# Kernel optimization log

Measured on AMD Instinct MI355X. Metric: run time of the kernel, lower is better.

Reference implementation:

```python
import math
import numpy as np
import jax, jax.numpy as jnp
from jax import lax

D_MODEL = 2048
BATCH = 2
SEQ = 4096
DEPTH = 2

HEAD_DIM = 128
ROPE_THETA = 500000.0
ROPE_FRACTION_DIV = 4
Q_BLK = 128
NEG = -1e30
FORCE = 1e6

A_HEADS = 8
A_LATENT = 512
IDX_HEADS = 16
IDX_DIM = 64
DSA_TOPK = 256

B_HEADS = 8
B_KV_GROUPS = 2
B_HPG = B_HEADS // B_KV_GROUPS
CMP_LEN = 32
CMP_STRIDE = 16
SLC_LEN = 64
SLC_TOPN = 16
WIN_LEN = 512

C_HEADS = 4
C_DIM = 128

BRANCH_W = A_HEADS * HEAD_DIM
N_BRANCH = 3

D_FF = int(math.ceil(8 * D_MODEL / 3 / 256)) * 256

ALPHA = (2 * DEPTH) ** 0.25
BETA = (8 * DEPTH) ** -0.25

A_Q_W = A_HEADS * HEAD_DIM
IDX_Q_W = IDX_HEADS * IDX_DIM
B_Q_W = B_HEADS * HEAD_DIM
B_KV_W = 3 * 2 * B_KV_GROUPS * HEAD_DIM
B_GATE_W = 3 * B_HEADS
C_QK_W = C_HEADS * 2 * C_DIM
C_V_W = C_HEADS * 2 * C_DIM
MERGE_GATE_W = N_BRANCH * D_MODEL
IN_SPLITS = (A_Q_W, A_LATENT, IDX_Q_W, IDX_DIM, IDX_HEADS,
             B_Q_W, B_KV_W, B_GATE_W,
             C_QK_W, C_QK_W, C_V_W,
             MERGE_GATE_W)
N_IN = sum(IN_SPLITS)
IN_OFFSETS = tuple(int(o) for o in np.cumsum(IN_SPLITS)[:-1])


f32 = jnp.float32


def layer_norm(x, g=None, b=None, eps=1e-5):
    xf = x.astype(f32)
    mu = xf.mean(-1, keepdims=True)
    var = jnp.mean(jnp.square(xf - mu), -1, keepdims=True)
    y = (xf - mu) * lax.rsqrt(var + eps)
    if g is not None:
        y = y * g.astype(f32) + b.astype(f32)
    return y.astype(x.dtype)


def rms_norm(x, g, eps=1e-6):
    xf = x.astype(f32)
    y = xf * lax.rsqrt(jnp.mean(jnp.square(xf), -1, keepdims=True) + eps)
    return (y * g.astype(f32)).astype(x.dtype)


def partial_rope(x, pos):
    d = x.shape[-1]
    r = d // ROPE_FRACTION_DIV
    half = r // 2
    inv = ROPE_THETA ** (-(jnp.arange(half, dtype=f32) * 2.0) / r)
    ang = pos.astype(f32)[:, None] * inv[None, :]
    cos = jnp.cos(ang)[:, None, :]
    sin = jnp.sin(ang)[:, None, :]
    x1 = x[..., :half].astype(f32)
    x2 = x[..., half:r].astype(f32)
    rot = jnp.concatenate([x1 * cos - x2 * sin, x2 * cos + x1 * sin], -1).astype(x.dtype)
    return jnp.concatenate([rot, x[..., r:]], -1)


def masked_softmax(s, mask):
    s = jnp.where(mask, s.astype(f32), NEG)
    s = s - s.max(-1, keepdims=True)
    p = jnp.exp(s) * mask
    return p / jnp.maximum(p.sum(-1, keepdims=True), 1e-30)


def sweep_query_blocks(block_fn, L):
    out = lax.map(block_fn, jnp.arange(L // Q_BLK))
    n, B, q, w = out.shape
    return out.transpose(1, 0, 2, 3).reshape(B, n * q, w)


def dsa_attention(q, k, v, iq, ik, iw):
    B, L = q.shape[:2]
    k_sel = min(DSA_TOPK, L // 4)
    scale = HEAD_DIM ** -0.5
    idx_scale = IDX_DIM ** -0.5
    key_pos = jnp.arange(L)
    gather = jax.vmap(lambda arr, ii: arr[ii])

    def block(j):
        t = j * Q_BLK + jnp.arange(Q_BLK)
        qb = lax.dynamic_slice_in_dim(q, j * Q_BLK, Q_BLK, 1)
        iqb = lax.dynamic_slice_in_dim(iq, j * Q_BLK, Q_BLK, 1)
        iwb = lax.dynamic_slice_in_dim(iw, j * Q_BLK, Q_BLK, 1)
        rel = jax.nn.relu(jnp.einsum('bqhd,bsd->bqhs', iqb, ik) * idx_scale)
        score = jnp.einsum('bqh,bqhs->bqs', iwb, rel).astype(f32)
        causal = key_pos[None, :] <= t[:, None]
        score = jnp.where(causal, score, NEG)
        _, idx = lax.top_k(score, k_sel)
        valid = idx <= t[None, :, None]
        kg = gather(k, idx)
        vg = gather(v, idx)
        s = jnp.einsum('bqhd,bqkhd->bhqk', qb, kg) * scale
        p = masked_softmax(s, valid[:, None])
        o = jnp.einsum('bhqk,bqkhd->bqhd', p, vg)
        return o.reshape(B, Q_BLK, A_HEADS * HEAD_DIM)

    return sweep_query_blocks(block, L)


def nsa_attention(q, k, v, gate_logits, cmp_w1, cmp_w2, cmp_pe):
    B, L = q.shape[:2]
    G, D = B_KV_GROUPS, HEAD_DIM
    scale = D ** -0.5
    n_cmp = (L - CMP_LEN) // CMP_STRIDE + 1
    starts = np.arange(n_cmp) * CMP_STRIDE
    tok = starts[:, None] + np.arange(CMP_LEN)[None, :]
    cmp_end = jnp.asarray(starts + CMP_LEN - 1)

    def compress(xs, w1, w2, pe):
        blk = xs[:, tok] + pe[None, None, :, None, :]
        blk = blk.transpose(0, 1, 3, 2, 4).reshape(B, n_cmp, G, CMP_LEN * D)
        return jax.nn.silu(blk @ w1) @ w2

    kc = compress(k[:, :, 0], cmp_w1[0], cmp_w2[0], cmp_pe[0])
    vc = compress(v[:, :, 0], cmp_w1[1], cmp_w2[1], cmp_pe[1])
    n_slc = L // SLC_LEN
    n_sel = min(SLC_TOPN, n_slc)
    slc_start = np.arange(n_slc) * SLC_LEN
    cover = jnp.asarray(((starts[:, None] < slc_start[None, :] + SLC_LEN)
                         & (starts[:, None] + CMP_LEN > slc_start[None, :])).astype(np.float32))
    ks_blk = k[:, :, 1].reshape(B, n_slc, SLC_LEN, G, D).transpose(0, 3, 1, 2, 4)
    vs_blk = v[:, :, 1].reshape(B, n_slc, SLC_LEN, G, D).transpose(0, 3, 1, 2, 4)
    gather2 = jax.vmap(jax.vmap(lambda blocks, ii: blocks[ii]))
    blk_id = jnp.arange(n_slc)
    pad = ((0, 0), (WIN_LEN, 0), (0, 0), (0, 0))
    kw_pad = jnp.pad(k[:, :, 2], pad)
    vw_pad = jnp.pad(v[:, :, 2], pad)
    gates = jax.nn.sigmoid(gate_logits.astype(f32))

    def block(j):
        t = j * Q_BLK + jnp.arange(Q_BLK)
        qb = lax.dynamic_slice_in_dim(q, j * Q_BLK, Q_BLK, 1).reshape(B, Q_BLK, G, B_HPG, D)
        gb = lax.dynamic_slice_in_dim(gates, j * Q_BLK, Q_BLK, 1).reshape(B, Q_BLK, G, B_HPG, 3)
        s = jnp.einsum('bqghd,bngd->bghqn', qb, kc) * scale
        p_cmp = masked_softmax(s, cmp_end[None, :] <= t[:, None])
        o_cmp = jnp.einsum('bghqn,bngd->bqghd', p_cmp, vc)
        imp = jnp.einsum('bghqn,nm->bgqm', p_cmp, cover)
        cur = t // SLC_LEN
        forced = ((blk_id[None, :] == 0) | (blk_id[None, :] == cur[:, None])
                  | (blk_id[None, :] == cur[:, None] - 1))
        admissible = blk_id[None, :] <= cur[:, None]
        imp = jnp.where(forced, FORCE, jnp.where(admissible, imp, NEG))
        _, sel = lax.top_k(imp, n_sel)
        kg = gather2(ks_blk, sel).reshape(B, G, Q_BLK, n_sel * SLC_LEN, D)
        vg = gather2(vs_blk, sel).reshape(B, G, Q_BLK, n_sel * SLC_LEN, D)
        tok_pos = sel[..., None] * SLC_LEN + jnp.arange(SLC_LEN)
        m_slc = (tok_pos <= t[None, None, :, None, None]).reshape(B, G, 1, Q_BLK, n_sel * SLC_LEN)
        s = jnp.einsum('bqghd,bgqxd->bghqx', qb, kg) * scale
        p = masked_softmax(s, m_slc)
        o_slc = jnp.einsum('bghqx,bgqxd->bqghd', p, vg)
        kw = lax.dynamic_slice_in_dim(kw_pad, j * Q_BLK, WIN_LEN + Q_BLK, 1)
        vw = lax.dynamic_slice_in_dim(vw_pad, j * Q_BLK, WIN_LEN + Q_BLK, 1)
        s_pos = j * Q_BLK - WIN_LEN + jnp.arange(WIN_LEN + Q_BLK)
        diff = t[:, None] - s_pos[None, :]
        m_win = (s_pos[None, :] >= 0) & (diff >= 0) & (diff < WIN_LEN)
        s = jnp.einsum('bqghd,bkgd->bghqk', qb, kw) * scale
        p = masked_softmax(s, m_win)
        o_win = jnp.einsum('bghqk,bkgd->bqghd', p, vw)
        o = gb[..., 0:1] * o_cmp + gb[..., 1:2] * o_slc + gb[..., 2:3] * o_win
        return o.reshape(B, Q_BLK, B_HEADS * D)

    return sweep_query_blocks(block, L)


def diff_attention(q, k, v, lam, subln_g, lam_init):
    B, L = q.shape[:2]
    scale = C_DIM ** -0.5
    lamf = lam.astype(f32)
    lam_val = (jnp.exp(jnp.sum(lamf[0] * lamf[1])) - jnp.exp(jnp.sum(lamf[2] * lamf[3])) + lam_init)
    key_pos = jnp.arange(L)

    def block(j):
        t = j * Q_BLK + jnp.arange(Q_BLK)
        qb = lax.dynamic_slice_in_dim(q, j * Q_BLK, Q_BLK, 1)
        s = jnp.einsum('bqhmd,bkhmd->bmhqk', qb, k) * scale
        p = masked_softmax(s, key_pos[None, :] <= t[:, None])
        attn = p[:, 0] - lam_val * p[:, 1]
        o = jnp.einsum('bhqk,bkhe->bqhe', attn, v)
        o = rms_norm(o, subln_g) * (1.0 - lam_init)
        return o.reshape(B, Q_BLK, C_HEADS * 2 * C_DIM)

    return sweep_query_blocks(block, L)


def token_mixing(u, w_in, a_lat_g, a_up, cmp_w1, cmp_w2, cmp_pe, lam, c_subln_g, w_br, w_o, lam_init):
    B, L, _ = u.shape
    pos = jnp.arange(L)
    h = u @ w_in
    aq, alat, iq, ik, iw, bq, bkv, bg, cq, ck, cv, gl = jnp.split(h, list(IN_OFFSETS), axis=-1)
    aq = partial_rope(aq.reshape(B, L, A_HEADS, HEAD_DIM), pos)
    akv = (rms_norm(alat, a_lat_g) @ a_up).reshape(B, L, 2, A_HEADS, HEAD_DIM)
    ak = partial_rope(akv[:, :, 0], pos)
    av = akv[:, :, 1]
    iq = partial_rope(iq.reshape(B, L, IDX_HEADS, IDX_DIM), pos)
    ik = partial_rope(layer_norm(ik)[:, :, None, :], pos)[:, :, 0]
    iw = iw * (IDX_HEADS ** -0.5)
    ya = dsa_attention(aq, ak, av, iq, ik, iw)
    bq = partial_rope(bq.reshape(B, L, B_HEADS, HEAD_DIM), pos)
    bkv = bkv.reshape(B, L, 3, 2, B_KV_GROUPS, HEAD_DIM)
    bk = partial_rope(bkv[:, :, :, 0].reshape(B, L, 3 * B_KV_GROUPS, HEAD_DIM), pos)
    bk = bk.reshape(B, L, 3, B_KV_GROUPS, HEAD_DIM)
    bv = bkv[:, :, :, 1]
    yb = nsa_attention(bq, bk, bv, bg.reshape(B, L, B_HEADS, 3), cmp_w1, cmp_w2, cmp_pe)
    cq = partial_rope(cq.reshape(B, L, C_HEADS * 2, C_DIM), pos).reshape(B, L, C_HEADS, 2, C_DIM)
    ck = partial_rope(ck.reshape(B, L, C_HEADS * 2, C_DIM), pos).reshape(B, L, C_HEADS, 2, C_DIM)
    cv = cv.reshape(B, L, C_HEADS, 2 * C_DIM)
    yc = diff_attention(cq, ck, cv, lam, c_subln_g, lam_init)
    y = jnp.stack([ya, yb, yc])
    br = jnp.einsum('rbse,red->rbsd', y, w_br)
    g = jax.nn.sigmoid(gl.astype(f32)).reshape(B, L, N_BRANCH, D_MODEL)
    merged = jnp.einsum('bsrd,rbsd->bsd', g, br)
    return merged @ w_o


def setup_inputs(seed: int = 0) -> dict:
    key = jax.random.key(seed)
    ks = jax.random.split(key, 18)

    def nrm(k, shape, s):
        return jax.random.normal(k, shape, f32) * s

    return {
        'x': nrm(ks[0], (BATCH, SEQ, D_MODEL), 1.0),
# ... rest of the reference not shown
```

## Files before the change

### kernel.hip

```cpp
#include <hip/hip_runtime.h>
#include <hip/hip_cooperative_groups.h>
#include <cstdio>
#include <cstdint>
namespace cg = cooperative_groups;

#define DI __device__ __forceinline__
#define LAS __attribute__((address_space(3)))
typedef unsigned short bf16_t;
typedef short bf16x8 __attribute__((ext_vector_type(8)));
typedef short s16x4 __attribute__((ext_vector_type(4)));
typedef float f32x4 __attribute__((ext_vector_type(4)));
typedef float f32x16 __attribute__((ext_vector_type(16)));
typedef unsigned u32x4 __attribute__((ext_vector_type(4)));
typedef unsigned u32x2 __attribute__((ext_vector_type(2)));
typedef unsigned long long u64;

constexpr int T = 8192, SL = 4096, DM = 2048, NPHYS = 14336, DFF = 5632, NIN = 14440;
constexpr int H_AQ = 0, H_ALAT = 1024, H_IQ = 1536, H_BQ = 2560, H_BKV = 3584, H_CQ = 5120, H_CK = 6144, H_GL = 8192;
constexpr float ALPHA = 1.4142135623730951f;
constexpr float C2 = 0.08838834764831845f * 1.4426950408889634f;
constexpr int NTHR = 512;
constexpr int LDS_BYTES = 147456, SLOT_OFF = 145408, XST_OFF = 146432, PD_OFF = 73728;

constexpr size_t al256(size_t x) { return (x + 255) & ~(size_t)255; }
// ... 14 lines not shown
constexpr size_t O_OC = O_S + (size_t)T * 2048 * 4;
constexpr size_t O_TMP = O_S;
constexpr size_t O_Z = O_OC;
constexpr size_t O_XBUF = O_S + (size_t)T * 4096 * 4;
constexpr size_t O_UBUF = O_XBUF + (size_t)T * DM * 4;
constexpr size_t O_AVT = O_UBUF + (size_t)T * DM * 2;
constexpr size_t O_BVT = O_AVT + (size_t)2 * 8 * 128 * 4096 * 2;
constexpr size_t O_CVT = O_BVT + (size_t)2 * 2 * 2 * 128 * 4096 * 2;
constexpr size_t O_AK = O_CVT + (size_t)2 * 4 * 256 * 4096 * 2;
constexpr size_t O_MISC = O_AK + (size_t)T * 1024 * 2;
constexpr size_t O_IKN = O_MISC + (size_t)T * 128 * 4;
constexpr size_t O_IWF = O_IKN + (size_t)T * 64 * 2;
constexpr size_t O_BG = O_IWF + (size_t)T * 16 * 4;
constexpr size_t O_SROW = O_BG + (size_t)T * 24 * 4;
constexpr size_t O_BLK = O_SROW + (size_t)T * 4;
constexpr size_t O_CPART = O_BLK + (size_t)2048 * 4096 * 2;
constexpr size_t O_KC = O_CPART + (size_t)8 * 2048 * 256 * 4;
constexpr size_t O_VCT = O_KC + (size_t)2 * 2 * 256 * 128 * 2;
constexpr size_t O_BITS = O_VCT + (size_t)2 * 2 * 128 * 256 * 2;
constexpr size_t O_SEL = O_BITS + (size_t)T * 64 * 8;
constexpr size_t O_ML = O_SEL + (size_t)2 * 2 * 4096 * 8;
constexpr size_t O_YA = O_ML + (size_t)2 * 8 * 4096 * 2 * 4;
constexpr size_t O_YB = O_YA + (size_t)T * 1024 * 2;
constexpr size_t O_YC = O_YB + (size_t)T * 1024 * 2;
constexpr size_t O_OCMP = O_YC + (size_t)T * 1024 * 2;
constexpr size_t O_OWIN = O_OCMP + (size_t)T * 1024 * 2;
constexpr size_t O_MERG = O_OWIN + (size_t)T * 1024 * 2;
constexpr size_t O_MODP = O_MERG + (size_t)T * DM * 2;
constexpr size_t O_MOD = O_MODP + (size_t)8 * 2 * 2 * 12288 * 4;
constexpr size_t O_ROPA = O_MOD + (size_t)2 * 2 * 12288 * 4;
constexpr size_t O_ROPI = O_ROPA + (size_t)4096 * 32 * 4;
constexpr size_t O_SCAL = O_ROPI + (size_t)4096 * 16 * 4;
constexpr size_t O_CTR = O_SCAL + 256;
constexpr size_t O_SC = O_CTR + 256;
constexpr size_t O_LNC = O_SC + 512;
constexpr size_t O_LNS = O_LNC + 1024;
constexpr size_t O_BAR = O_LNS + (size_t)2 * 32 * 256 * 16 * 4;
constexpr size_t WS_TOTAL = O_BAR + 3456 * 4;

struct Params {
  const float *x, *c, *w_ada, *b_ada, *w_in, *a_lat_g, *a_up, *cmp_w1, *cmp_w2, *cmp_pe, *lam, *subln_g, *w_br, *w_o, *w_f1, *w_f2, *ln_g, *ln_b;
  float* out;
  unsigned char* ws;
};

DI unsigned cvtpk(float lo, float hi) { unsigned r; asm volatile("v_cvt_pk_bf16_f32 %0, %1, %2" : "=v"(r) : "v"(lo), "v"(hi)); return r; }
DI float bf2f(bf16_t b) { return __uint_as_float(((unsigned)b) << 16); }
DI bf16_t f2bf(float f) { return (bf16_t)(cvtpk(f, 0.f) & 0xffffu); }
DI float wsum(float v) { for (int o = 32; o; o >>= 1) v += __shfl_xor(v, o); return v; }
DI float sigm(float x) { return __builtin_amdgcn_rcpf(1.f + __expf(-x)); }
DI float silu(float x) { return x * __builtin_amdgcn_rcpf(1.f + __expf(-x)); }
DI int crow(int r, int hi) { return (r & 3) + 8 * (r >> 2) + 4 * hi; }
DI float vmin_raw(float a, float b) { float r; asm("v_min_f32_e32 %0, %1, %2" : "=v"(r) : "v"(a), "v"(b)); return r; }
DI int ltid() { int t = threadIdx.x; asm volatile("" : "+v"(t)); return t; }
DI int lbid() { int b = blockIdx.x; asm volatile("" : "+s"(b)); return b; }
#define PHASE_VARS const int tid = ltid(), bid = lbid(), nblk = gridDim.x, gtid = bid * NTHR + tid, gthreads = nblk * NTHR, lane = tid & 63, wid = tid >> 6, gw = bid * 8 + wid, nw = nblk * 8; (void)gtid; (void)gthreads; (void)lane; (void)wid; (void)gw; (void)nw;

struct MapId { int off; DI int operator()(int n) const { return n + off; } };
struct MapIn { DI int operator()(int n) const {
    if (n < 2560) return n;
    if (n < 5120) return n + 80;
    return n + 104; } };
struct MapMisc { DI int operator()(int n) const { return n < 80 ? 2560 + n : (n < 104 ? 5200 + (n - 80) : -1); } };
struct MapF1 { DI int operator()(int n) const { const int q = n >> 5, r = n & 31; return r < 16 ? q * 16 + r : DFF + q * 16 + (r - 16); } };

template <class Map>
DI void conv_T(bf16_t* __restrict__ dst, const float* __restrict__ src, int K, int ldsrc, int nphys, Map map, const float* __restrict__ kscale, float* tile) {
  const int tid = ltid(), ntn = nphys >> 6, ntiles = (K >> 6) * ntn;
// ... 41 lines not shown
    if (gam) {
      float s = 0; for (int i = 0; i < 8; ++i) s += v[i][0] + v[i][1] + v[i][2] + v[i][3];
      const float mu = wsum(s) * (1.f / DM);
      float q = 0; for (int i = 0; i < 8; ++i) for (int j = 0; j < 4; ++j) { const float d = v[i][j] - mu; q += d * d; }
      const float rstd = rsqrtf(wsum(q) * (1.f / DM) + 1e-5f);
#pragma unroll
      for (int i = 0; i < 8; ++i) { const f32x4 g = *(const f32x4*)(gam + i * 256 + lane * 4), b = *(const f32x4*)(bet + i * 256 + lane * 4);
        for (int j = 0; j < 4; ++j) v[i][j] = (v[i][j] - mu) * rstd * g[j] + b[j];
        *(f32x4*)(xout + (size_t)row * DM + i * 256 + lane * 4) = v[i]; }
    }
    if (uout) {
      const float* mb = modl + (row >> 12) * 12288;
      float s = 0; for (int i = 0; i < 8; ++i) s += v[i][0] + v[i][1] + v[i][2] + v[i][3];
      const float mu = wsum(s) * (1.f / DM);
      float q = 0; for (int i = 0; i < 8; ++i) for (int j = 0; j < 4; ++j) { const float d = v[i][j] - mu; q += d * d; }
      const float rstd = rsqrtf(wsum(q) * (1.f / DM) + 1e-5f);
#pragma unroll
      for (int i = 0; i < 8; ++i) { const int c = i * 256 + lane * 4;
        const f32x4 sc = *(const f32x4*)(mb + sc_idx * 2048 + c), sh = *(const f32x4*)(mb + sh_idx * 2048 + c);
        float o[4]; for (int j = 0; j < 4; ++j) o[j] = (v[i][j] - mu) * rstd * (1.f + sc[j]) + sh[j];
        u32x2 w = {cvtpk(o[0], o[1]), cvtpk(o[2], o[3])};
        *(u32x2*)(uout + (size_t)row * DM + c) = w; }
    }
  }
}

constexpr int BM = 256, BK = 64, HALF = 128, HTB = HALF * BK * 2, NXCD = 8, WGM = 8;
DI int lds_byte(int r, int c) { const int st = (r >> 4) * 2 + (c >> 5), rr = r & 15, cc = c & 31, ob = rr * 64 + cc * 2; return st * 1024 + (ob ^ (((ob >> 9) & 1) << 5)); }
DI void stage_rc(int b, int& R, int& C) { const int st = b / 1024, sb = b % 1024, swz = sb ^ (((sb >> 9) & 1) << 5); R = (st >> 1) * 16 + swz / 64; C = (st & 1) * 32 + (swz % 64) / 2; }
DI int perm32(int rho) { const int n = rho >> 4, i = rho & 15; return 8 * (i >> 2) + 4 * n + (i & 3); }
struct Unit { int pm, pn; };
struct Gemm { const bf16_t* A; const bf16_t* Bt; int M, N, K, lda, ldb; };
struct Sched {
  int nM, nN, nwg, G, c;
  DI void init(int M, int N, int G_, int c_) { nM = M / BM; nN = N / BM; nwg = nM * nN; G = G_; c = c_; }
  DI bool next(int i, Unit& u) const {
    const long L = (long)i * G + c; if (L >= nwg) return false;
    int wgid = (int)L; { const int q = nwg / NXCD, r = nwg % NXCD, xcd = wgid % NXCD, off = wgid / NXCD; wgid = (xcd < r ? xcd * (q + 1) : r * (q + 1) + (xcd - r) * q) + off; }
    const int nig = WGM * nN, gid = wgid / nig, fm = gid * WGM, gsz = (nM - fm) < WGM ? (nM - fm) : WGM;
    u.pm = fm + ((wgid % nig) % gsz); u.pn = (wgid % nig) / gsz; return true;
  }
};

template <class Epi>
DI void gemm_phase(LAS unsigned char* lds, const Gemm g, const Sched& S, const Epi& E) {
  const int tid = ltid(), wid = __builtin_amdgcn_readfirstlane(tid >> 6), lane = tid & 63, wr = wid >> 2, wc = wid & 3, fr = lane & 15, fq = lane >> 4;
  const int K = g.K, nt = K / BK;
  unsigned voffA[2], voffB[2];
#pragma unroll
  for (int i = 0; i < 2; ++i) { int R, C; stage_rc(tid * 16 + i * 8192, R, C); const int Rb = Epi::PERM ? ((R & ~31) + perm32(R & 31)) : R;
    voffA[i] = (unsigned)(R * g.lda + C) * 2u; voffB[i] = (unsigned)(Rb * g.ldb + C) * 2u; }
  const size_t kstep = (size_t)(BK * 2);
  const size_t hstepA = (size_t)HALF * g.lda * 2, hstepB = (size_t)HALF * g.ldb * 2;
  const size_t tstepA = 2 * hstepA, tstepB = 2 * hstepB;
  const unsigned ldsw = (unsigned)wid * 1024u;
  const int aoff = lds_byte(wr * 64 + fr, fq * 8), boff = lds_byte(wc * 32 + fr, fq * 8);
#define PG8_SA(b, h) (((b) * 2 + (h)) * HTB)
#define PG8_SB(b, h) ((4 + (b) * 2 + (h)) * HTB)
#define PG8_STAGE(bufoff, gbase, voff) do { _Pragma("unroll") for (int _i = 0; _i < 2; ++_i) \
        __builtin_amdgcn_global_load_lds((const unsigned*)((const char*)(gbase) + (voff)[_i]), (LAS unsigned*)(lds + (bufoff) + ldsw + _i * 8192), 16, 0, 0); } while (0)
#define PG8_LDA(dst, b, h) do { _Pragma("unroll") for (int m = 0; m < 4; ++m) _Pragma("unroll") for (int k = 0; k < 2; ++k) dst[m][k] = *(const LAS bf16x8*)(lds + PG8_SA(b, h) + aoff + m * 2048 + k * 1024); } while (0)
#define PG8_LDB(dst, b, h) do { _Pragma("unroll") for (int n = 0; n < 2; ++n) _Pragma("unroll") for (int k = 0; k < 2; ++k) dst[n][k] = *(const LAS bf16x8*)(lds + PG8_SB(b, h) + boff + n * 2048 + k * 1024); } while (0)
#define PG8_MMA(ai, bj, At, Bt) do { __builtin_amdgcn_s_setprio(1); _Pragma("unroll") for (int m = 0; m < 4; ++m) _Pragma("unroll") for (int n = 0; n < 2; ++n) _Pragma("unroll") for (int k = 0; k < 2; ++k) \
        acc[ai][bj][m][n] = __builtin_amdgcn_mfma_f32_16x16x32_bf16(Bt[n][k], At[m][k], acc[ai][bj][m][n], 0, 0, 0); __builtin_amdgcn_s_setprio(0); } while (0)
#define PG8_WAIT_V(n) asm volatile("s_waitcnt vmcnt(" #n ")" ::: "memory")
#define PG8_WAIT_L(n) asm volatile("s_waitcnt lgkmcnt(" #n ")" ::: "memory")
#define PG8_BAR __builtin_amdgcn_s_barrier()
#define PG8_SCHED __builtin_amdgcn_sched_barrier(0)
  Unit cur, nxt; int ui = 0;
  if (!S.next(0, cur)) return;
  f32x4 acc[2][2][4][2];
#pragma unroll
  for (int a = 0; a < 2; ++a)
// ... 129 lines not shown
  }
};

struct EpiF32 {
  static constexpr bool PERM = false, AFTER_DRAIN = false;
  float* C; int ldc;
  DI void operator()(const AccT& acc, const Unit& u, int wr, int wc, int fr, int fq) const {
#pragma unroll
    for (int ai = 0; ai < 2; ++ai)
#pragma unroll
      for (int m = 0; m < 4; ++m) { float* rowp = C + (size_t)(u.pm * BM + ai * HALF + wr * 64 + m * 16 + fr) * ldc + u.pn * BM + wc * 32 + 4 * fq;
#pragma unroll
        for (int bj = 0; bj < 2; ++bj)
#pragma unroll
          for (int n = 0; n < 2; ++n) *(f32x4*)(rowp + bj * HALF + n * 16) = acc[ai][bj][m][n]; }
  }
};

struct EpiHalfF32 {
  static constexpr bool PERM = false, AFTER_DRAIN = false;
  float* C;
  DI void operator()(const AccT& acc, const Unit& u, int wr, int wc, int fr, int fq) const {
#pragma unroll
    for (int ai = 0; ai < 2; ++ai)
#pragma unroll
      for (int m = 0; m < 4; ++m) { float* rowp = C + (size_t)(u.pm * BM + ai * HALF + wr * 64 + m * 16 + fr) * 128 + wc * 32 + 4 * fq;
#pragma unroll
        for (int n = 0; n < 2; ++n) *(f32x4*)(rowp + n * 16) = acc[ai][0][m][n]; }
  }
};

struct EpiGate {
  static constexpr bool PERM = true, AFTER_DRAIN = false;
  const bf16_t* h; float* tmp; bf16_t* merged; int r;
  DI void operator()(const AccT& acc, const Unit& u, int wr, int wc, int fr, int fq) const {
#pragma unroll
    for (int ai = 0; ai < 2; ++ai)
#pragma unroll
      for (int m = 0; m < 4; ++m) {
        const int row = u.pm * BM + ai * HALF + wr * 64 + m * 16 + fr;
#pragma unroll
        for (int bj = 0; bj < 2; ++bj) {
          const int c8 = u.pn * BM + bj * HALF + wc * 32 + 8 * fq;
          const bf16x8 gt = *(const bf16x8*)(h + (size_t)row * NPHYS + H_GL + r * 2048 + c8);
          bf16_t* mp = merged + (size_t)row * DM + c8;
          f32x4 a0 = acc[ai][bj][m][0], a1 = acc[ai][bj][m][1];
#pragma unroll
          for (int j = 0; j < 4; ++j) { a0[j] *= bf2f((bf16_t)gt[j]); a1[j] *= bf2f((bf16_t)gt[4 + j]); }
          if (r > 0) { const bf16x8 pv = *(const bf16x8*)mp;
#pragma unroll
            for (int j = 0; j < 4; ++j) { a0[j] += bf2f((bf16_t)pv[j]); a1[j] += bf2f((bf16_t)pv[4 + j]); } }
          { u32x4 w = {cvtpk(a0[0], a0[1]), cvtpk(a0[2], a0[3]), cvtpk(a1[0], a1[1]), cvtpk(a1[2], a1[3])}; *(u32x4*)mp = w; }
        }
      }
  }
};

struct EpiRes {
  static constexpr bool PERM = false, AFTER_DRAIN = false;
  const float* xin; const float* gv  ; float* z;
  DI void operator()(const AccT& acc, const Unit& u, int wr, int wc, int fr, int fq) const {
#pragma unroll
    for (int ai = 0; ai < 2; ++ai)
#pragma unroll
      for (int m = 0; m < 4; ++m) {
        const int row = u.pm * BM + ai * HALF + wr * 64 + m * 16 + fr, b = row >> 12;
#pragma unroll
        for (int bj = 0; bj < 2; ++bj)
#pragma unroll
          for (int n = 0; n < 2; ++n) { const int c = u.pn * BM + bj * HALF + wc * 32 + n * 16 + 4 * fq;
            const f32x4 xv = *(const f32x4*)(xin + (size_t)row * DM + c), g = *(const f32x4*)(gv + b * 12288 + c);
            f32x4 o; for (int j = 0; j < 4; ++j) o[j] = ALPHA * xv[j] + g[j] * acc[ai][bj][m][n][j];
            *(f32x4*)(z + (size_t)row * DM + c) = o; }
      }
  }
};
// ... 582 lines not shown
      __builtin_amdgcn_fence(__ATOMIC_ACQUIRE, "agent");
      xb_add(&bar[XB_XGEN(bx)], 1u);
      asm volatile("s_waitcnt vmcnt(0)" ::: "memory");
    } else {
      XB_SPIN(xb_ld(&bar[XB_XGEN(bx)]) == gen, bar);
      __builtin_amdgcn_fence(__ATOMIC_ACQUIRE, "agent");
      asm volatile("s_waitcnt vmcnt(0)" ::: "memory");
    }
  }
  __syncthreads();
}

__global__ void __launch_bounds__(NTHR) fwd_megakernel(Params p) {
  extern __shared__ __attribute__((aligned(16))) unsigned char shm[];
  cg::grid_group grid = cg::this_grid();
  LAS unsigned char* ldsl = (LAS unsigned char*)shm;
  unsigned char* lds = shm;
  unsigned char* ws = p.ws;

  bf16_t* hbuf = (bf16_t*)(ws + O_H);
  float* modp = (float*)(ws + O_MODP);
  float* mod = (float*)(ws + O_MOD);
  float* ropeA = (float*)(ws + O_ROPA);
  float* ropeI = (float*)(ws + O_ROPI);
  float* scal = (float*)(ws + O_SCAL);
  unsigned* ctr = (unsigned*)(ws + O_CTR);
  bf16_t* ubuf = (bf16_t*)(ws + O_UBUF);
  float* xbuf = (float*)(ws + O_XBUF);
  int* slot = (int*)(lds + SLOT_OFF);

  { PHASE_VARS
  if (bid == 0) {
    if (tid < 16) ctr[tid] = 0u;
    if (tid < 128) ((unsigned*)(ws + O_SC))[tid] = 0u;
    if (tid < 256) ((unsigned*)(ws + O_LNC))[tid] = 0u;
    for (int i = tid; i < XCD_BAR_WORDS; i += NTHR) ((unsigned*)(ws + O_BAR))[i] = 0u;
    if (tid < 2) { const float* lm = p.lam + tid * 4 * 128; float s0 = 0, s1 = 0; for (int i = 0; i < 128; ++i) { s0 += lm[i] * lm[128 + i]; s1 += lm[256 + i] * lm[384 + i]; }
      const float lam_init = 0.8f - 0.6f * expf(-0.3f * (float)tid);
      scal[tid * 2] = expf(s0) - expf(s1) + lam_init; scal[tid * 2 + 1] = 1.f - lam_init; }
  }
  for (int i = gtid; i < 4096 * 24; i += gthreads) {
    const int pos = i / 24, f = i % 24;
    float inv; if (f < 16) inv = powf(500000.f, -((float)f * 2.f) / 32.f); else inv = powf(500000.f, -((float)(f - 16) * 2.f) / 16.f);
    const float ang = (float)pos * inv;
    const double kk = rint((double)ang * 0.15915494309189535); const float red = (float)((double)ang - kk * 6.283185307179586);
    const float cs = cosf(red), sn = sinf(red);
    if (f < 16) { ropeA[pos * 32 + f] = cs; ropeA[pos * 32 + 16 + f] = sn; } else { ropeI[pos * 16 + (f - 16)] = cs; ropeI[pos * 16 + 8 + (f - 16)] = sn; }
  }
  float* csl = (float*)lds;
  for (int i = tid; i < 4096; i += NTHR) csl[i] = silu(p.c[i]);
  __syncthreads();
  for (int i = gtid; i < 8 * 2 * 12288; i += gthreads) {
    const int col = i % 12288, l = (i / 12288) & 1, kc = i / (2 * 12288);
    const float* w = p.w_ada + (size_t)l * 2048 * 12288 + (size_t)(kc * 256) * 12288 + col;
    float a0 = 0, a1 = 0;
#pragma unroll 8
    for (int k = 0; k < 256; ++k) { const float wv = w[(size_t)k * 12288]; a0 += csl[kc * 256 + k] * wv; a1 += csl[2048 + kc * 256 + k] * wv; }
    modp[((size_t)(kc * 2 + l) * 2 + 0) * 12288 + col] = a0; modp[((size_t)(kc * 2 + l) * 2 + 1) * 12288 + col] = a1;
  }
  __syncthreads();
  }
  convert_layer(p, 0, (float*)lds);
  grid.sync();
  volatile LAS unsigned* xst = (volatile LAS unsigned*)(ldsl + XST_OFF);
  if (threadIdx.x == 0) { xst[0] = 0u; xst[1] = 0u; }
  __syncthreads();
  XcdBarrier xb = xcd_barrier_post((unsigned*)(ws + O_BAR), xst);
// ... 68 lines not shown
        __builtin_amdgcn_fence(__ATOMIC_ACQUIRE, "agent"); asm volatile("s_waitcnt vmcnt(0)" ::: "memory"); }
      __syncthreads(); }
    { PHASE_VARS const float* cpart = (const float*)(ws + O_CPART); bf16_t* kc_ = (bf16_t*)(ws + O_KC); bf16_t* vct = (bf16_t*)(ws + O_VCT);
      float* hid = (float*)lds; float* red = (float*)lds + 128;
      for (int row = bid; row < 2048; row += nblk) {
        const int kv = row >> 10, rr = row & 1023, b = rr >> 9, n = (rr & 511) >> 1, g = rr & 1;
        __syncthreads();
        if (tid < 128) { float s = 0; for (int k = 0; k < 8; ++k) s += cpart[((size_t)k * 2048 + row) * 256 + kv * 128 + tid]; hid[tid] = silu(s); }
        __syncthreads();
        { const int cp = tid & 127, part = tid >> 7; const float* w2 = p.cmp_w2 + (size_t)(l * 2 + kv) * 128 * 128;
          float s = 0; for (int c = part * 32; c < part * 32 + 32; ++c) s += hid[c] * w2[c * 128 + cp];
          red[part * 128 + cp] = s; }
        __syncthreads();
        if (tid < 128) { const float s = red[tid] + red[128 + tid] + red[256 + tid] + red[384 + tid];
          if (kv == 0) kc_[(size_t)((b * 2 + g) * 256 + n) * 128 + tid] = f2bf(s); else vct[(size_t)((b * 2 + g) * 128 + tid) * 256 + n] = f2bf(s); }
      }
    }
    xcd_barrier(xb);
    { PHASE_VARS float* pcmp = (float*)(ws + O_PCMP); float* ml = (float*)(ws + O_ML);
      for (;;) {
        const int it = fetch_item(ctr + l * 4 + 1, slot);
        if (it >= 256) break;
        f32x16 o[4]; float mo, lo;
        const int r32 = lane & 31, hi = lane >> 5;
        const int qb = 15 - it / 16, r = it % 16, b = r >> 3, hh = r & 7, g = hh >> 2, rowg0 = b * SL + qb * 256;
        attn_core_skew<M_CMP>(ldsl, hbuf + (size_t)rowg0 * NPHYS + H_BQ + hh * 128, NPHYS, (const bf16_t*)(ws + O_KC) + (size_t)((b * 2 + g) * 256) * 128, 128,
                         (const bf16_t*)(ws + O_VCT) + (size_t)((b * 2 + g) * 128) * 256, 256, qb * 256, 0, 4, nullptr,
                         pcmp + ((size_t)(b * 8 + hh) * SL + qb * 256) * 256, o, mo, lo);
        store_o_bf16(ldsl, (bf16_t*)(ws + O_OCMP), rowg0, hh * 128, o);
        if (hi == 0) { float* mp = ml + ((size_t)(b * 8 + hh) * SL + qb * 256 + wid * 32 + r32) * 2; mp[0] = mo; mp[1] = lo; }
      }
    }
    xcd_barrier(xb);
    { PHASE_VARS const u64* sel = (const u64*)(ws + O_SEL); const float* bgt = (const float*)(ws + O_BG); const u64* bits = (const u64*)(ws + O_BITS);
      unsigned* scnt = (unsigned*)(ws + O_SC) + l * 64;
      for (;;) {
        const int it0 = fetch_item(ctr + l * 4 + 2, slot);
        if (it0 >= 1088) break;
        if (it0 < 64) {
          const int b = it0 >> 5, g = (it0 >> 4) & 1, qb = 15 - (it0 & 15);
          const float* pcmp = (const float*)(ws + O_PCMP); const float* ml = (const float*)(ws + O_ML); u64* selw_ = (u64*)(ws + O_SEL);
          for (int qq = 0; qq < 32; ++qq) {
            const int t = qb * 256 + wid * 32 + qq, m = lane, tc = t >= 31 ? ((t - 31) >> 4) : -1;
            float imp = 0.f;
            for (int hh = 0; hh < 4; ++hh) { const size_t rb = (size_t)(b * 8 + g * 4 + hh) * SL + t; const float* base = pcmp + rb * 256;
              const float mm = ml[rb * 2], ll = ml[rb * 2 + 1]; const float inv = ll > 0.f ? 1.f / ll : 0.f;
              const float NI = -__builtin_inff();
              const f32x4 s4 = 4 * m <= tc ? *(const f32x4*)(base + 4 * m) : (f32x4){NI, NI, NI, NI}; const float sm1 = (m > 0 && 4 * m - 1 <= tc) ? base[4 * m - 1] : NI;
              float ps = __builtin_amdgcn_exp2f((sm1 - mm) * C2);
              for (int j = 0; j < 4; ++j) ps += __builtin_amdgcn_exp2f((s4[j] - mm) * C2);
              imp += ps * inv; }
            const int cur = t >> 6;
            const bool forced = (m == 0) | (m == cur) | (m == cur - 1), adm = m <= cur;
            const float v = forced ? 1e6f : (adm ? imp : -1e30f);
            int rank = 0;
#pragma unroll
            for (int jj = 0; jj < 64; ++jj) { const float vj = __int_as_float(__builtin_amdgcn_readlane(__float_as_int(v), jj)); rank += (vj > v || (vj == v && jj < m)) ? 1 : 0; }
            const u64 w = __ballot(rank < 16);
            if (lane == 0) selw_[(size_t)(b * 2 + g) * SL + t] = w;
          }
          asm volatile("s_waitcnt vmcnt(0)" ::: "memory"); __syncthreads();
          if (ltid() == 0) { __builtin_amdgcn_fence(__ATOMIC_RELEASE, "agent"); asm volatile("s_waitcnt vmcnt(0)" ::: "memory");
            __hip_atomic_fetch_add(scnt + (b * 2 + g) * 16 + qb, 1u, __ATOMIC_RELAXED, __HIP_MEMORY_SCOPE_AGENT); }
          continue;
        }
        int it;
        if (it0 < 576) { const int j = it0 - 64; it = (j >> 5) * 48 + (j & 31); }
        else if (it0 < 832) { const int j = it0 - 576; it = (j >> 4) * 48 + 32 + (j & 15); }
        else it = 768 + (it0 - 832);
        f32x16 o[4]; float mo, lo;
        const int r32 = lane & 31, hi = lane >> 5;
        if (it >= 768) {
          const int i2 = it - 768, qb = 15 - i2 / 16, r = i2 % 16, b = r >> 3, hh = r & 7, g = hh >> 2, rowg0 = b * SL + qb * 256;
          const int jlo = 4 * qb - 8 > 0 ? 4 * qb - 8 : 0;
          attn_core_skew<M_WINDOW>(ldsl, hbuf + (size_t)rowg0 * NPHYS + H_BQ + hh * 128, NPHYS, hbuf + (size_t)(b * SL) * NPHYS + H_BKV + (8 + g) * 128, NPHYS,
                              (const bf16_t*)(ws + O_BVT) + (size_t)(((b * 2 + 1) * 2 + g) * 128) * SL, SL, qb * 256, jlo, 4 * qb + 4, nullptr, nullptr, o, mo, lo);
          store_o_bf16(ldsl, (bf16_t*)(ws + O_OWIN), rowg0, hh * 128, o);
          continue;
        }
        const int qb = 15 - it / 48, r = it % 48;
        if (r < 16) {
          f32x16 o8[8];
          const int b = r >> 3, vh = r & 7, head = vh >> 1, mp = vh & 1, rowg0 = b * SL + qb * 256;
          attn_core<M_CAUSAL, 256>(ldsl, hbuf + (size_t)rowg0 * NPHYS + H_CQ + (head * 2 + mp) * 128, NPHYS, hbuf + (size_t)(b * SL) * NPHYS + H_CK + (head * 2 + mp) * 128, NPHYS,
                              (const bf16_t*)(ws + O_CVT) + (size_t)((b * 4 + head) * 256) * SL, SL, qb * 256, 0, 4 * qb + 4, nullptr, nullptr, o8, mo, lo);
          __syncthreads();
          { const int t2 = ltid(), l2 = t2 & 63, w2 = t2 >> 6, r2_ = l2 & 31, h2 = l2 >> 5;
            LAS unsigned char* pw = ldsl + w2 * 17408;
#pragma unroll
            for (int rr = 0; rr < 16; ++rr)
#pragma unroll
              for (int d = 0; d < 8; ++d) *(LAS bf16_t*)(pw + ((rr & 3) + 8 * (rr >> 2) + 4 * h2) * 544 + (d * 32 + r2_) * 2) = f2bf(o8[d][rr]);
            asm volatile("s_waitcnt lgkmcnt(0)" ::: "memory");
            bf16_t* ocp = (bf16_t*)(ws + O_OC) + (size_t)(rowg0 + w2 * 32) * 2048 + head * 512 + mp * 256;
#pragma unroll
            for (int i = 0; i < 16; ++i) { const int c = i * 64 + l2, row = c >> 5, c16 = c & 31;
              *(u32x4*)(ocp + (size_t)row * 2048 + c16 * 8) = *(const LAS u32x4*)(pw + row * 544 + c16 * 16); }
            asm volatile("s_waitcnt lgkmcnt(0)" ::: "memory"); }
        } else if (r < 32) {
          const int r2 = r - 16, b = r2 >> 3, hh = r2 & 7, rowg0 = b * SL + qb * 256;
          attn_core_skew<M_BITS>(ldsl, hbuf + (size_t)rowg0 * NPHYS + H_AQ + hh * 128, NPHYS, (const bf16_t*)(ws + O_AK) + (size_t)(b * SL) * 1024 + hh * 128, 1024,
                            (const bf16_t*)(ws + O_AVT) + (size_t)((b * 8 + hh) * 128) * SL, SL, qb * 256, 0, 4 * qb + 4, bits + (size_t)rowg0 * 64, nullptr, o, mo, lo);
          store_o_bf16(ldsl, (bf16_t*)(ws + O_YA), rowg0, hh * 128, o);
        } else {
          const int r2 = r - 32, b = r2 >> 3, hh = r2 & 7, g = hh >> 2, rowg0 = b * SL + qb * 256;
          if (ltid() == 0) { unsigned sp_ = 0; while (__hip_atomic_load(scnt + (b * 2 + g) * 16 + qb, __ATOMIC_RELAXED, __HIP_MEMORY_SCOPE_AGENT) < 1u) { __builtin_amdgcn_s_sleep(1); if (++sp_ > (1u << 24)) break; }
            __builtin_amdgcn_fence(__ATOMIC_ACQUIRE, "agent"); asm volatile("s_waitcnt vmcnt(0)" ::: "memory"); }
          __syncthreads();
          attn_core_skew<M_SLC>(ldsl, hbuf + (size_t)rowg0 * NPHYS + H_BQ + hh * 128, NPHYS, hbuf + (size_t)(b * SL) * NPHYS + H_BKV + (4 + g) * 128, NPHYS,
                           (const bf16_t*)(ws + O_BVT) + (size_t)(((b * 2 + 0) * 2 + g) * 128) * SL, SL, qb * 256, 0, 4 * qb + 4, sel + (size_t)(b * 2 + g) * SL + qb * 256, nullptr, o, mo, lo);
          store_o_bf16(ldsl, (bf16_t*)(ws + O_YB), rowg0, hh * 128, o);
        }
      }
      (void)bgt;
    }
    xcd_barrier(xb);
    { PHASE_VARS const bf16_t* ocmp = (const bf16_t*)(ws + O_OCMP); const bf16_t* owin = (const bf16_t*)(ws + O_OWIN); bf16_t* yb = (bf16_t*)(ws + O_YB); const float* bgt = (const float*)(ws + O_BG);
      for (int row = gw; row < T; row += nw) {
#pragma unroll
        for (int hq = 0; hq < 2; ++hq) { const int c0 = hq * 512 + lane * 8, hh = c0 >> 7; const float* gp = bgt + (size_t)row * 24 + hh * 3; const float g0 = gp[0], g1 = gp[1], g2 = gp[2];
          const size_t rw = (size_t)row * 1024 + c0;
          const bf16x8 a = *(const bf16x8*)(ocmp + rw), b8 = *(const bf16x8*)(yb + rw), c8 = *(const bf16x8*)(owin + rw);
          float v[8]; for (int q = 0; q < 8; ++q) v[q] = g0 * bf2f((bf16_t)a[q]) + g1 * bf2f((bf16_t)b8[q]) + g2 * bf2f((bf16_t)c8[q]);
          *(u32x4*)(yb + rw) = (u32x4){cvtpk(v[0], v[1]), cvtpk(v[2], v[3]), cvtpk(v[4], v[5]), cvtpk(v[6], v[7])}; }
      }
    }
    { PHASE_VARS const bf16_t* oc = (const bf16_t*)(ws + O_OC); bf16_t* yc = (bf16_t*)(ws + O_YC);
      const float lamv = scal[l * 2], omli = scal[l * 2 + 1];
      for (int it = gw; it < T * 4; it += nw) {
        const int row = it >> 2, head = it & 3;
        const s16x4 a = *(const s16x4*)(oc + (size_t)row * 2048 + head * 512 + lane * 4), b4 = *(const s16x4*)(oc + (size_t)row * 2048 + head * 512 + 256 + lane * 4);
        float v[4], s = 0; for (int j = 0; j < 4; ++j) { v[j] = bf2f((bf16_t)a[j]) - lamv * bf2f((bf16_t)b4[j]); s += v[j] * v[j]; }
        const float rs = rsqrtf(wsum(s) * (1.f / 256.f) + 1e-6f);
        const f32x4 gg = *(const f32x4*)(p.subln_g + l * 256 + lane * 4);
        float o4[4]; for (int j = 0; j < 4; ++j) o4[j] = v[j] * rs * gg[j] * omli;
        *(u32x2*)(yc + (size_t)row * 1024 + head * 256 + lane * 4) = (u32x2){cvtpk(o4[0], o4[1]), cvtpk(o4[2], o4[3])};
      }
    }
    xcd_barrier(xb);
    for (int r = 0; r < 3; ++r) { PHASE_VARS
      const bf16_t* yr = (const bf16_t*)(ws + (r == 0 ? O_YA : (r == 1 ? O_YB : O_YC)));
      Gemm g{yr, (const bf16_t*)(ws + O_WBR) + (size_t)r * 2048 * 1024, T, 2048, 1024, 1024, 1024}; Sched S; S.init(T, 2048, nblk, bid);
      EpiGate E{hbuf, (float*)(ws + O_TMP), (bf16_t*)(ws + O_MERG), r};
      gemm_phase(ldsl, g, S, E);
    }
    xcd_barrier(xb);
    { PHASE_VARS Gemm g{(const bf16_t*)(ws + O_MERG), (const bf16_t*)(ws + O_WO), T, 2048, 2048, 2048, 2048}; Sched S; S.init(T, 2048, nblk, bid);
      EpiLnFused E{xin, modl + 2 * 2048, p.ln_g + (size_t)(l * 2 + 0) * 2048, p.ln_b + (size_t)(l * 2 + 0) * 2048, (float*)(ws + O_X1), modl, 3, 4, ubuf,
                   (float*)(ws + O_LNS), (unsigned*)(ws + O_LNC) + (l * 2 + 0) * 64};
      gemm_phase(ldsl, g, S, E); }
    xcd_barrier(xb);
    { PHASE_VARS Gemm g{ubuf, (const bf16_t*)(ws + O_WF1), T, 2 * DFF, 2048, 2048, 2048}; Sched S; S.init(T, 2 * DFF, nblk, bid);
      EpiSwiglu E{(bf16_t*)(ws + O_HID)};
      gemm_phase(ldsl, g, S, E); }
    xcd_barrier(xb);
    { PHASE_VARS Gemm g{(const bf16_t*)(ws + O_HID), (const bf16_t*)(ws + O_WF2), T, 2048, DFF, DFF, DFF}; Sched S; S.init(T, 2048, nblk, bid);
      EpiLnFused E{(const float*)(ws + O_X1), modl + 5 * 2048, p.ln_g + (size_t)(l * 2 + 1) * 2048, p.ln_b + (size_t)(l * 2 + 1) * 2048, xnext, mod + 2 * 12288, 0, 1, l == 0 ? ubuf : nullptr,
                   (float*)(ws + O_LNS), (unsigned*)(ws + O_LNC) + (l * 2 + 1) * 64};
      gemm_phase(ldsl, g, S, E); }
    if (l == 0) { xcd_barrier(xb); convert_layer(p, 1, (float*)lds); xcd_barrier(xb); }
  }
}

extern "C" void kernel_launch(void* const* d_in, const int* in_sizes, int n_in, void* d_out, int out_size, void* d_ws, size_t ws_size, hipStream_t stream) {
  (void)in_sizes; (void)n_in; (void)out_size;
  static int grid_blocks = 0;
  if (!grid_blocks) {
    hipError_t e = hipFuncSetAttribute((const void*)fwd_megakernel, hipFuncAttributeMaxDynamicSharedMemorySize, LDS_BYTES);
    if (e != hipSuccess) fprintf(stderr, "hipFuncSetAttribute failed: %s\n", hipGetErrorString(e));
    int dev = 0, cus = 0, per_cu = 0;
    hipGetDevice(&dev);
    hipDeviceGetAttribute(&cus, hipDeviceAttributeMultiprocessorCount, dev);
    hipOccupancyMaxActiveBlocksPerMultiprocessor(&per_cu, fwd_megakernel, NTHR, LDS_BYTES);
    if (per_cu < 1) per_cu = 1;
    grid_blocks = cus;
    if (ws_size < WS_TOTAL) fprintf(stderr, "workspace too small: %zu < %zu\n", ws_size, (size_t)WS_TOTAL);
// ... 12 lines not shown
```

Before: 4.384 ms.

## Split NSA selection into its own phase and stream branch GEMMs per tile

```diff
diff --git a/kernel.hip b/kernel.hip
--- a/kernel.hip
+++ b/kernel.hip
@@ -70,8 +70,7 @@
 constexpr size_t O_ROPI = O_ROPA + (size_t)4096 * 32 * 4;
 constexpr size_t O_SCAL = O_ROPI + (size_t)4096 * 16 * 4;
 constexpr size_t O_CTR = O_SCAL + 256;
-constexpr size_t O_SC = O_CTR + 256;
-constexpr size_t O_LNC = O_SC + 512;
+constexpr size_t O_LNC = O_CTR + 256;
 constexpr size_t O_LNS = O_LNC + 1024;
 constexpr size_t O_BAR = O_LNS + (size_t)2 * 32 * 256 * 16 * 4;
 constexpr size_t WS_TOTAL = O_BAR + 3456 * 4;
@@ -179,13 +178,17 @@
 struct Unit { int pm, pn; };
 struct Gemm { const bf16_t* A; const bf16_t* Bt; int M, N, K, lda, ldb; };
 struct Sched {
-  int nM, nN, nwg, G, c;
-  DI void init(int M, int N, int G_, int c_) { nM = M / BM; nN = N / BM; nwg = nM * nN; G = G_; c = c_; }
+  int nM, nN, nwg, G, c, strm;
+  DI void init(int M, int N, int G_, int c_) { nM = M / BM; nN = N / BM; nwg = nM * nN; G = G_; c = c_; strm = 0; }
+  DI void tile_of(int wgid, Unit& u) const {
+    { const int q = nwg / NXCD, r = nwg % NXCD, xcd = wgid % NXCD, off = wgid / NXCD; wgid = (xcd < r ? xcd * (q + 1) : r * (q + 1) + (xcd - r) * q) + off; }
+    const int nig = WGM * nN, gid = wgid / nig, fm = gid * WGM, gsz = (nM - fm) < WGM ? (nM - fm) : WGM;
+    u.pm = fm + ((wgid % nig) % gsz); u.pn = (wgid % nig) / gsz;
+  }
   DI bool next(int i, Unit& u) const {
+    if (strm) { if (i >= strm || c >= nwg) return false; tile_of(c, u); u.pm += nM * i; u.pn += nN * i; return true; }
     const long L = (long)i * G + c; if (L >= nwg) return false;
-    int wgid = (int)L; { const int q = nwg / NXCD, r = nwg % NXCD, xcd = wgid % NXCD, off = wgid / NXCD; wgid = (xcd < r ? xcd * (q + 1) : r * (q + 1) + (xcd - r) * q) + off; }
-    const int nig = WGM * nN, gid = wgid / nig, fm = gid * WGM, gsz = (nM - fm) < WGM ? (nM - fm) : WGM;
-    u.pm = fm + ((wgid % nig) % gsz); u.pn = (wgid % nig) / gsz; return true;
+    tile_of((int)L, u); return true;
   }
 };
 
@@ -381,16 +384,17 @@
 
 struct EpiGate {
   static constexpr bool PERM = true, AFTER_DRAIN = false;
-  const bf16_t* h; float* tmp; bf16_t* merged; int r;
+  const bf16_t* h; float* tmp; bf16_t* merged;
   DI void operator()(const AccT& acc, const Unit& u, int wr, int wc, int fr, int fq) const {
 #pragma unroll
     for (int ai = 0; ai < 2; ++ai)
 #pragma unroll
       for (int m = 0; m < 4; ++m) {
-        const int row = u.pm * BM + ai * HALF + wr * 64 + m * 16 + fr;
+        const int r = u.pm >> 5;
+        const int row = (u.pm & 31) * BM + ai * HALF + wr * 64 + m * 16 + fr;
 #pragma unroll
         for (int bj = 0; bj < 2; ++bj) {
-          const int c8 = u.pn * BM + bj * HALF + wc * 32 + 8 * fq;
+          const int c8 = (u.pn & 7) * BM + bj * HALF + wc * 32 + 8 * fq;
           const bf16x8 gt = *(const bf16x8*)(h + (size_t)row * NPHYS + H_GL + r * 2048 + c8);
           bf16_t* mp = merged + (size_t)row * DM + c8;
           f32x4 a0 = acc[ai][bj][m][0], a1 = acc[ai][bj][m][1];
@@ -1039,7 +1043,6 @@
   { PHASE_VARS
   if (bid == 0) {
     if (tid < 16) ctr[tid] = 0u;
-    if (tid < 128) ((unsigned*)(ws + O_SC))[tid] = 0u;
     if (tid < 256) ((unsigned*)(ws + O_LNC))[tid] = 0u;
     for (int i = tid; i < XCD_BAR_WORDS; i += NTHR) ((unsigned*)(ws + O_BAR))[i] = 0u;
     if (tid < 2) { const float* lm = p.lam + tid * 4 * 128; float s0 = 0, s1 = 0; for (int i = 0; i < 128; ++i) { s0 += lm[i] * lm[128 + i]; s1 += lm[256 + i] * lm[384 + i]; }
@@ -1174,42 +1177,32 @@
       }
     }
     xcd_barrier(xb);
+    { PHASE_VARS const float* pcmp = (const float*)(ws + O_PCMP); const float* ml = (const float*)(ws + O_ML); u64* sel = (u64*)(ws + O_SEL);
+      for (int it = gw; it < 2 * 2 * SL; it += nw) {
+        const int t = it & (SL - 1), bg = it >> 12, b = bg >> 1, g = bg & 1, m = lane, tc = t >= 31 ? ((t - 31) >> 4) : -1;
+        float imp = 0.f;
+        for (int hh = 0; hh < 4; ++hh) { const size_t rb = (size_t)(b * 8 + g * 4 + hh) * SL + t; const float* base = pcmp + rb * 256;
+          const float mm = ml[rb * 2], ll = ml[rb * 2 + 1]; const float inv = ll > 0.f ? 1.f / ll : 0.f;
+          const float NI = -__builtin_inff();
+          const f32x4 s4 = 4 * m <= tc ? *(const f32x4*)(base + 4 * m) : (f32x4){NI, NI, NI, NI}; const float sm1 = (m > 0 && 4 * m - 1 <= tc) ? base[4 * m - 1] : NI;
+          float ps = __builtin_amdgcn_exp2f((sm1 - mm) * C2);
+          for (int j = 0; j < 4; ++j) ps += __builtin_amdgcn_exp2f((s4[j] - mm) * C2);
+          imp += ps * inv; }
+        const int cur = t >> 6;
+        const bool forced = (m == 0) | (m == cur) | (m == cur - 1), adm = m <= cur;
+        const float v = forced ? 1e6f : (adm ? imp : -1e30f);
+        int rank = 0;
+#pragma unroll
+        for (int jj = 0; jj < 64; ++jj) { const float vj = __int_as_float(__builtin_amdgcn_readlane(__float_as_int(v), jj)); rank += (vj > v || (vj == v && jj < m)) ? 1 : 0; }
+        const u64 w = __ballot(rank < 16);
+        if (lane == 0) sel[it] = w;
+      }
+    }
+    xcd_barrier(xb);
     { PHASE_VARS const u64* sel = (const u64*)(ws + O_SEL); const float* bgt = (const float*)(ws + O_BG); const u64* bits = (const u64*)(ws + O_BITS);
-      unsigned* scnt = (unsigned*)(ws + O_SC) + l * 64;
       for (;;) {
-        const int it0 = fetch_item(ctr + l * 4 + 2, slot);
-        if (it0 >= 1088) break;
-        if (it0 < 64) {
-          const int b = it0 >> 5, g = (it0 >> 4) & 1, qb = 15 - (it0 & 15);
-          const float* pcmp = (const float*)(ws + O_PCMP); const float* ml = (const float*)(ws + O_ML); u64* selw_ = (u64*)(ws + O_SEL);
-          for (int qq = 0; qq < 32; ++qq) {
-            const int t = qb * 256 + wid * 32 + qq, m = lane, tc = t >= 31 ? ((t - 31) >> 4) : -1;
-            float imp = 0.f;
-            for (int hh = 0; hh < 4; ++hh) { const size_t rb = (size_t)(b * 8 + g * 4 + hh) * SL + t; const float* base = pcmp + rb * 256;
-              const float mm = ml[rb * 2], ll = ml[rb * 2 + 1]; const float inv = ll > 0.f ? 1.f / ll : 0.f;
-              const float NI = -__builtin_inff();
-              const f32x4 s4 = 4 * m <= tc ? *(const f32x4*)(base + 4 * m) : (f32x4){NI, NI, NI, NI}; const float sm1 = (m > 0 && 4 * m - 1 <= tc) ? base[4 * m - 1] : NI;
-              float ps = __builtin_amdgcn_exp2f((sm1 - mm) * C2);
-              for (int j = 0; j < 4; ++j) ps += __builtin_amdgcn_exp2f((s4[j] - mm) * C2);
-              imp += ps * inv; }
-            const int cur = t >> 6;
-            const bool forced = (m == 0) | (m == cur) | (m == cur - 1), adm = m <= cur;
-            const float v = forced ? 1e6f : (adm ? imp : -1e30f);
-            int rank = 0;
-#pragma unroll
-            for (int jj = 0; jj < 64; ++jj) { const float vj = __int_as_float(__builtin_amdgcn_readlane(__float_as_int(v), jj)); rank += (vj > v || (vj == v && jj < m)) ? 1 : 0; }
-            const u64 w = __ballot(rank < 16);
-            if (lane == 0) selw_[(size_t)(b * 2 + g) * SL + t] = w;
-          }
-          asm volatile("s_waitcnt vmcnt(0)" ::: "memory"); __syncthreads();
-          if (ltid() == 0) { __builtin_amdgcn_fence(__ATOMIC_RELEASE, "agent"); asm volatile("s_waitcnt vmcnt(0)" ::: "memory");
-            __hip_atomic_fetch_add(scnt + (b * 2 + g) * 16 + qb, 1u, __ATOMIC_RELAXED, __HIP_MEMORY_SCOPE_AGENT); }
-          continue;
-        }
-        int it;
-        if (it0 < 576) { const int j = it0 - 64; it = (j >> 5) * 48 + (j & 31); }
-        else if (it0 < 832) { const int j = it0 - 576; it = (j >> 4) * 48 + 32 + (j & 15); }
-        else it = 768 + (it0 - 832);
+        const int it = fetch_item(ctr + l * 4 + 2, slot);
+        if (it >= 1024) break;
         f32x16 o[4]; float mo, lo;
         const int r32 = lane & 31, hi = lane >> 5;
         if (it >= 768) {
@@ -1246,9 +1239,6 @@
           store_o_bf16(ldsl, (bf16_t*)(ws + O_YA), rowg0, hh * 128, o);
         } else {
           const int r2 = r - 32, b = r2 >> 3, hh = r2 & 7, g = hh >> 2, rowg0 = b * SL + qb * 256;
-          if (ltid() == 0) { unsigned sp_ = 0; while (__hip_atomic_load(scnt + (b * 2 + g) * 16 + qb, __ATOMIC_RELAXED, __HIP_MEMORY_SCOPE_AGENT) < 1u) { __builtin_amdgcn_s_sleep(1); if (++sp_ > (1u << 24)) break; }
-            __builtin_amdgcn_fence(__ATOMIC_ACQUIRE, "agent"); asm volatile("s_waitcnt vmcnt(0)" ::: "memory"); }
-          __syncthreads();
           attn_core_skew<M_SLC>(ldsl, hbuf + (size_t)rowg0 * NPHYS + H_BQ + hh * 128, NPHYS, hbuf + (size_t)(b * SL) * NPHYS + H_BKV + (4 + g) * 128, NPHYS,
                            (const bf16_t*)(ws + O_BVT) + (size_t)(((b * 2 + 0) * 2 + g) * 128) * SL, SL, qb * 256, 0, 4 * qb + 4, sel + (size_t)(b * 2 + g) * SL + qb * 256, nullptr, o, mo, lo);
           store_o_bf16(ldsl, (bf16_t*)(ws + O_YB), rowg0, hh * 128, o);
@@ -1280,10 +1270,10 @@
       }
     }
     xcd_barrier(xb);
-    for (int r = 0; r < 3; ++r) { PHASE_VARS
-      const bf16_t* yr = (const bf16_t*)(ws + (r == 0 ? O_YA : (r == 1 ? O_YB : O_YC)));
-      Gemm g{yr, (const bf16_t*)(ws + O_WBR) + (size_t)r * 2048 * 1024, T, 2048, 1024, 1024, 1024}; Sched S; S.init(T, 2048, nblk, bid);
-      EpiGate E{hbuf, (float*)(ws + O_TMP), (bf16_t*)(ws + O_MERG), r};
+    { PHASE_VARS
+      static_assert(O_YB == O_YA + (size_t)T * 1024 * 2 && O_YC == O_YB + (size_t)T * 1024 * 2, "branch outputs must be contiguous");
+      Gemm g{(const bf16_t*)(ws + O_YA), (const bf16_t*)(ws + O_WBR), T, 2048, 1024, 1024, 1024}; Sched S; S.init(T, 2048, nblk, bid); S.strm = 3;
+      EpiGate E{hbuf, (float*)(ws + O_TMP), (bf16_t*)(ws + O_MERG)};
       gemm_phase(ldsl, g, S, E);
     }
     xcd_barrier(xb);
```

New measurement: 4.366 ms. No clear change (-0.4%).
